# Kernel tuning notes

Measured on AMD Instinct MI355X. Metric: run time of the kernel, lower is better.

Reference implementation:

```python
import math
import jax, jax.numpy as jnp
from jax import lax
import numpy as np

D_MODEL = 1024
BATCH = 32
SEQ = 2048
DEPTH = 2

HEAD_DIM = 64
A_HEADS = 6
IDX_HEADS = 8
IDX_DIM = 64
A_TOPK_MAX = 256
A_Q_BLOCK = 128
B_SLOTS = 4
B_PATTERNS = ((128, 1), (512, 4), (2048, 16))
B_GROUPS = 3
B_PAD = 2048
B_Q_BLOCK = 64
C_HEADS = 6
C_BLOCK = 256
C_TOPK = 3
C_Q_CHUNK = 32
N_BUCKETS = 32
MAX_DISTANCE = 2048
N_BIAS_HEADS = A_HEADS + B_GROUPS * B_SLOTS + C_HEADS
D_FF = 4 * D_MODEL
PLE_DIM = 256
N_BRANCH = 3
ALPHA = (2 * DEPTH) ** 0.25
BETA = (8 * DEPTH) ** -0.25
LN_EPS = 1e-5
NEG = -1e30

IN_WIDTHS = (
    A_HEADS * HEAD_DIM, HEAD_DIM, HEAD_DIM,
    IDX_HEADS * IDX_DIM, IDX_DIM, IDX_HEADS,
    B_GROUPS * B_SLOTS * HEAD_DIM, B_SLOTS * HEAD_DIM, B_SLOTS * HEAD_DIM,
    C_HEADS * HEAD_DIM, C_HEADS * HEAD_DIM, C_HEADS * HEAD_DIM,
)
D_IN = sum(IN_WIDTHS)
SPLIT_POINTS = tuple(int(c) for c in np.cumsum(IN_WIDTHS)[:-1])


def layer_norm(x, g, b):
    xf = x.astype(jnp.float32)
    mu = jnp.mean(xf, axis=-1, keepdims=True)
    var = jnp.mean(jnp.square(xf - mu), axis=-1, keepdims=True)
    return ((xf - mu) * lax.rsqrt(var + LN_EPS) * g + b).astype(x.dtype)


def rel_bucket(dist):
    n = jnp.maximum(dist, 0)
    max_exact = N_BUCKETS // 2
    nf = jnp.maximum(n, 1).astype(jnp.float32)
    large = max_exact + (jnp.log(nf / max_exact) / math.log(MAX_DISTANCE / max_exact)
                         * (N_BUCKETS - max_exact)).astype(jnp.int32)
    large = jnp.minimum(large, N_BUCKETS - 1)
    return jnp.where(n < max_exact, n, large)


def masked_softmax(logits, mask):
    return jax.nn.softmax(jnp.where(mask, logits.astype(jnp.float32), NEG), axis=-1)


def dsa_mixer(q, k, v, iq, ik, iw, bias_tab):
    bsz, s_len = q.shape[0], q.shape[1]
    topk = min(A_TOPK_MAX, s_len // 4)
    scale = HEAD_DIM ** -0.5
    iscale = IDX_DIM ** -0.5
    kpos = jnp.arange(s_len)
    qloc = jnp.arange(A_Q_BLOCK)

    def block(t0):
        qb = lax.dynamic_slice_in_dim(q, t0, A_Q_BLOCK, axis=1)
        iqb = lax.dynamic_slice_in_dim(iq, t0, A_Q_BLOCK, axis=1)
        iwb = lax.dynamic_slice_in_dim(iw, t0, A_Q_BLOCK, axis=1)
        tpos = t0 + qloc
        sc = jnp.einsum('bqhd,bsd->bqhs', iqb, ik) * iscale
        index = jnp.einsum('bqh,bqhs->bqs', iwb, jax.nn.relu(sc)).astype(jnp.float32)
        causal = kpos[None, :] <= tpos[:, None]
        index = jnp.where(causal[None], index, -jnp.inf)
        _, sel = lax.top_k(index, topk)
        ksel = jax.vmap(lambda kb, ib: kb[ib])(k, sel)
        vsel = jax.vmap(lambda vb, ib: vb[ib])(v, sel)
        dist = tpos[None, :, None] - sel
        bias = jnp.moveaxis(bias_tab[rel_bucket(dist)], -1, 2)
        logits = jnp.einsum('bqhd,bqkd->bqhk', qb, ksel).astype(jnp.float32) * scale + bias
        probs = masked_softmax(logits, (dist >= 0)[:, :, None, :])
        return jnp.einsum('bqhk,bqkd->bqhd', probs.astype(v.dtype), vsel)

    starts = jnp.arange(s_len // A_Q_BLOCK) * A_Q_BLOCK
    out = lax.map(block, starts)
    return jnp.moveaxis(out, 0, 1).reshape(bsz, s_len, A_HEADS * HEAD_DIM)


def dilated_mixer(q, k, v, bias_tab):
    bsz, s_len = q.shape[0], q.shape[1]
    scale = HEAD_DIM ** -0.5
    kp = jnp.pad(k, ((0, 0), (B_PAD, 0), (0, 0), (0, 0)))
    vp = jnp.pad(v, ((0, 0), (B_PAD, 0), (0, 0), (0, 0)))
    qloc = jnp.arange(B_Q_BLOCK)

    def block(t0):
        qb = lax.dynamic_slice_in_dim(q, t0, B_Q_BLOCK, axis=1)
        tpos = t0 + qloc
        maxes, denoms, outs = [], [], []
        for g, (win, dil) in enumerate(B_PATTERNS):
            offs = jnp.arange(win // dil + 1) * dil
            kc = lax.dynamic_slice_in_dim(kp, t0 + B_PAD - win, B_Q_BLOCK + win, axis=1)
            vc = lax.dynamic_slice_in_dim(vp, t0 + B_PAD - win, B_Q_BLOCK + win, axis=1)
            lidx = qloc[:, None] + win - offs[None, :]
            kg = kc[:, lidx]
            vg = vc[:, lidx]
            bias = bias_tab[rel_bucket(offs), g * B_SLOTS:(g + 1) * B_SLOTS].T
            logits = jnp.einsum('bqhd,bqjhd->bqhj', qb[:, :, g], kg).astype(jnp.float32) * scale + bias
            valid = (tpos[:, None] - offs[None, :]) >= 0
            logits = jnp.where(valid[None, :, None, :], logits, NEG)
            m = jnp.max(logits, axis=-1, keepdims=True)
            e = jnp.exp(logits - m)
            den = jnp.sum(e, axis=-1, keepdims=True)
            outs.append(jnp.einsum('bqhj,bqjhd->bqhd', (e / den).astype(v.dtype), vg))
            maxes.append(m)
            denoms.append(den)
        m_all = jnp.stack(maxes)
        wts = jnp.stack(denoms) * jnp.exp(m_all - jnp.max(m_all, axis=0, keepdims=True))
        wts = wts / jnp.sum(wts, axis=0, keepdims=True)
        return jnp.sum(wts.astype(v.dtype) * jnp.stack(outs), axis=0)

    starts = jnp.arange(s_len // B_Q_BLOCK) * B_Q_BLOCK
    out = lax.map(block, starts)
    return jnp.moveaxis(out, 0, 1).reshape(bsz, s_len, B_SLOTS * HEAD_DIM)


def moba_mixer(q, k, v, bias_tab):
    bsz, s_len, n_h, dh = q.shape
    scale = dh ** -0.5
    nblk = -(-s_len // C_BLOCK)
    pad = nblk * C_BLOCK - s_len
    kp = jnp.pad(k, ((0, 0), (0, pad), (0, 0), (0, 0)))
    vp = jnp.pad(v, ((0, 0), (0, pad), (0, 0), (0, 0)))
    kb = kp.reshape(bsz, nblk, C_BLOCK, n_h, dh)
    k_mean = jnp.mean(kb, axis=2)
    kbh = jnp.moveaxis(kb, 3, 1)
    vbh = jnp.moveaxis(vp.reshape(bsz, nblk, C_BLOCK, n_h, dh), 3, 1)
    ntop = min(C_TOPK, nblk)
    bi = jnp.arange(bsz)[:, None, None, None]
    hi = jnp.arange(n_h)[None, None, :, None]
    tab_h = bias_tab.T
    kin = jnp.arange(C_BLOCK)
    qloc = jnp.arange(C_Q_CHUNK)

    def chunk(t0):
        qc = lax.dynamic_slice_in_dim(q, t0, C_Q_CHUNK, axis=1)
        tpos = t0 + qloc
        cur = t0 // C_BLOCK
        gate = jnp.einsum('bqhd,bnhd->bqhn', qc, k_mean).astype(jnp.float32)
        gate = jnp.where(jnp.arange(nblk) < cur, gate, -jnp.inf)
        _, sel = lax.top_k(gate, ntop)
        ksel = kbh[bi, hi, sel]
        vsel = vbh[bi, hi, sel]
        dist_sel = tpos[None, :, None, None, None] - (sel[..., None] * C_BLOCK + kin)
        bias_sel = tab_h[hi[..., None], rel_bucket(dist_sel)]
        l_sel = jnp.einsum('bqhd,bqhnkd->bqhnk', qc, ksel).astype(jnp.float32) * scale + bias_sel
        valid_sel = jnp.broadcast_to((sel < cur)[..., None], l_sel.shape)
        kown = lax.dynamic_slice_in_dim(kp, cur * C_BLOCK, C_BLOCK, axis=1)
        vown = lax.dynamic_slice_in_dim(vp, cur * C_BLOCK, C_BLOCK, axis=1)
        dist_own = tpos[:, None] - (cur * C_BLOCK + kin)[None, :]
        bias_own = jnp.moveaxis(bias_tab[rel_bucket(dist_own)], -1, 1)[None]
        l_own = jnp.einsum('bqhd,bkhd->bqhk', qc, kown).astype(jnp.float32) * scale + bias_own
        valid_own = jnp.broadcast_to((dist_own >= 0)[None, :, None, :], l_own.shape)
        n_sel = ntop * C_BLOCK
        logits = jnp.concatenate([l_sel.reshape(bsz, C_Q_CHUNK, n_h, n_sel), l_own], axis=-1)
        mask = jnp.concatenate([valid_sel.reshape(bsz, C_Q_CHUNK, n_h, n_sel), valid_own], axis=-1)
        probs = masked_softmax(logits, mask).astype(v.dtype)
        p_sel = probs[..., :n_sel].reshape(bsz, C_Q_CHUNK, n_h, ntop, C_BLOCK)
        p_own = probs[..., n_sel:]
        return (jnp.einsum('bqhnk,bqhnkd->bqhd', p_sel, vsel)
                + jnp.einsum('bqhk,bkhd->bqhd', p_own, vown))

    starts = jnp.arange(s_len // C_Q_CHUNK) * C_Q_CHUNK
    out = lax.map(chunk, starts)
    return jnp.moveaxis(out, 0, 1).reshape(bsz, s_len, n_h * dh)


def setup_inputs(seed: int = 0) -> dict:
    key = jax.random.key(seed)
    ks = jax.random.split(key, 20)

    def nrm(k, shape, fan_in, gain=1.0):
        return jax.random.normal(k, shape, jnp.float32) * (gain * fan_in ** -0.5)

    def small(k, shape, s=0.02):
        return jax.random.normal(k, shape, jnp.float32) * s

    a_w = A_HEADS * HEAD_DIM
    b_w = B_SLOTS * HEAD_DIM
    c_w = C_HEADS * HEAD_DIM
    return {
        "x": jax.random.normal(ks[0], (BATCH, SEQ, D_MODEL), jnp.float32),
        "p": jax.random.normal(ks[1], (DEPTH, BATCH, SEQ, PLE_DIM), jnp.float32),
        "w_in": nrm(ks[2], (DEPTH, D_MODEL, D_IN), D_MODEL),
        "w_gate": nrm(ks[3], (DEPTH, D_MODEL, N_BRANCH * D_MODEL), D_MODEL),
        "w_br_a": nrm(ks[4], (DEPTH, a_w, D_MODEL), a_w, BETA),
        "w_br_b": nrm(ks[5], (DEPTH, b_w, D_MODEL), b_w, BETA),
        "w_br_c": nrm(ks[6], (DEPTH, c_w, D_MODEL), c_w, BETA),
        "w_out": nrm(ks[7], (DEPTH, D_MODEL, D_MODEL), D_MODEL, BETA),
        "ln1_g": 1.0 + small(ks[8], (DEPTH, D_MODEL)),
        "ln1_b": small(ks[9], (DEPTH, D_MODEL)),
        "w_up": nrm(ks[10], (DEPTH, D_MODEL, D_FF), D_MODEL, BETA),
        "w_down": nrm(ks[11], (DEPTH, D_FF, D_MODEL), D_FF, BETA),
        "w_ple_gate": nrm(ks[12], (DEPTH, D_MODEL, D_MODEL), D_MODEL),
        "w_ple": nrm(ks[13], (DEPTH, PLE_DIM, D_MODEL), PLE_DIM, BETA),
        "ln2_g": 1.0 + small(ks[14], (DEPTH, D_MODEL)),
        "ln2_b": small(ks[15], (DEPTH, D_MODEL)),
        "rel_bias": small(ks[16], (N_BUCKETS, N_BIAS_HEADS), 0.1),
    }


def reference(x, p, w_in, w_gate, w_br_a, w_br_b, w_br_c, w_out, ln1_g, ln1_b,
              w_up, w_down, w_ple_gate, w_ple, ln2_g, ln2_b, rel_bias):
    bsz, s_len, _ = x.shape
    bias_a = rel_bias[:, :A_HEADS]
    bias_b = rel_bias[:, A_HEADS:A_HEADS + B_GROUPS * B_SLOTS]
    bias_c = rel_bias[:, A_HEADS + B_GROUPS * B_SLOTS:]
    for i in range(DEPTH):
        proj = x @ w_in[i]
        aq, ak, av, iq, ik, iw, bq, bk, bv, cq, ck, cv = jnp.split(proj, SPLIT_POINTS, axis=-1)
        o_a = dsa_mixer(aq.reshape(bsz, s_len, A_HEADS, HEAD_DIM), ak, av,
                        iq.reshape(bsz, s_len, IDX_HEADS, IDX_DIM), ik, iw, bias_a)
        o_b = dilated_mixer(bq.reshape(bsz, s_len, B_GROUPS, B_SLOTS, HEAD_DIM),
                            bk.reshape(bsz, s_len, B_SLOTS, HEAD_DIM),
                            bv.reshape(bsz, s_len, B_SLOTS, HEAD_DIM), bias_b)
        o_c = moba_mixer(cq.reshape(bsz, s_len, C_HEADS, HEAD_DIM),
                         ck.reshape(bsz, s_len, C_HEADS, HEAD_DIM),
                         cv.reshape(bsz, s_len, C_HEADS, HEAD_DIM), bias_c)
        gates = jax.nn.sigmoid(x @ w_gate[i]).reshape(bsz, s_len, N_BRANCH, D_MODEL)
        merged = (gates[:, :, 0] * (o_a @ w_br_a[i])
                  + gates[:, :, 1] * (o_b @ w_br_b[i])
                  + gates[:, :, 2] * (o_c @ w_br_c[i]))
        x = layer_norm(ALPHA * x + merged @ w_out[i], ln1_g[i], ln1_b[i])
        h = jnp.square(jax.nn.relu(x @ w_up[i])) @ w_down[i]
        ple = jax.nn.sigmoid(x @ w_ple_gate[i]) * (p[i] @ w_ple[i])
        x = layer_norm(ALPHA * x + h + ple, ln2_g[i], ln2_b[i])
    return x
```

## Files before the change

### kernel.hip

```cpp
#include <hip/hip_runtime.h>
#include <hip/hip_cooperative_groups.h>
#include <cstdio>
namespace cg = cooperative_groups;

#define LAS __attribute__((address_space(3)))
#define DI __device__ __forceinline__
typedef unsigned short bf16_t;
typedef short bf16x8 __attribute__((ext_vector_type(8)));
typedef float f32x2 __attribute__((ext_vector_type(2)));
typedef float f32x4 __attribute__((ext_vector_type(4)));
typedef float f32x16 __attribute__((ext_vector_type(16)));
typedef unsigned u32x2 __attribute__((ext_vector_type(2)));
typedef unsigned u32x4 __attribute__((ext_vector_type(4)));
typedef __bf16 bf2_t __attribute__((ext_vector_type(2)));

constexpr int MTOK = 65536, SEQ = 2048, DM = 1024, NB = 32, DFF = 4096, PLE = 256;
constexpr int RM_LD = 2816;
constexpr int C_AQ = 0, C_AK = 384, C_IQ = 448, C_IK = 960, C_BQ = 1024, C_BK = 1792, C_CQ = 2048, C_CK = 2432;
constexpr int T_ROWS = 768;
constexpr int R_AV = 0, R_BV = 64, R_CV = 320, R_IW = 704;
constexpr int NWIN = 3584;
constexpr float ALPHA = 1.41421356237309515f;
constexpr float LOG2E = 1.44269504088896341f;
constexpr float SC2 = 0.125f * LOG2E;
// ... 2 lines not shown

constexpr size_t WO_IN = 0;
constexpr size_t WO_G = WO_IN + (size_t)NWIN * 1024;
constexpr size_t WO_BA = WO_G + (size_t)3072 * 1024;
constexpr size_t WO_BB = WO_BA + (size_t)1024 * 384;
constexpr size_t WO_BC = WO_BB + (size_t)1024 * 256;
constexpr size_t WO_OUT = WO_BC + (size_t)1024 * 384;
constexpr size_t WO_UP = WO_OUT + (size_t)1024 * 1024;
constexpr size_t WO_DN = WO_UP + (size_t)4096 * 1024;
constexpr size_t WO_PG = WO_DN + (size_t)1024 * 4096;
constexpr size_t WO_PL = WO_PG + (size_t)1024 * 1024;
constexpr size_t W_LAYER = WO_PL + (size_t)1024 * 256;

constexpr size_t WS_WB = 0;
constexpr size_t WS_LUT = WS_WB + 2 * W_LAYER * 2;
constexpr size_t WS_KMEAN = WS_LUT + (size_t)24 * 2048 * 4;
constexpr size_t WS_MASK = WS_KMEAN + (size_t)32 * 6 * 8 * 64 * 4;
constexpr size_t WS_XB = WS_MASK + (size_t)MTOK * 64 * 4;
constexpr size_t WS_PB = WS_XB + (size_t)MTOK * 1024 * 2;
constexpr size_t WS_OABC = WS_PB + (size_t)2 * MTOK * 256 * 2;
constexpr size_t WS_R1 = WS_OABC + (size_t)MTOK * 1024 * 2;
constexpr size_t WS_BAR = WS_R1 + (size_t)MTOK * 4096 * 2;
constexpr size_t WS_STATS = WS_BAR + (size_t)4096 * 4;
constexpr size_t WS_END = WS_STATS + (size_t)MTOK * 2 * 4;

struct Args {
    const float* in[17];
    float* out;
    unsigned char* ws;
    int ph_lo, ph_hi;
};

DI unsigned short f2bf(float f) { unsigned u = __float_as_uint(f); u += 0x7FFFu + ((u >> 16) & 1u); return (unsigned short)(u >> 16); }
DI unsigned pk2(float lo, float hi) { f32x2 v = {lo, hi}; bf2_t b = __builtin_convertvector(v, bf2_t); return __builtin_bit_cast(unsigned, b); }
DI float bf_lo(unsigned w) { return __uint_as_float(w << 16); }
DI float bf_hi(unsigned w) { return __uint_as_float(w & 0xFFFF0000u); }
DI float bf2f(bf16_t b) { return __uint_as_float(((unsigned)b) << 16); }
DI float sigmoidf_(float x) { return __builtin_amdgcn_rcpf(1.0f + __expf(-x)); }
#define MFMA32(a, b, c) __builtin_amdgcn_mfma_f32_32x32x16_bf16((a), (b), (c), 0, 0, 0)

namespace pg8 {
constexpr int BM = 256, BK = 64, HALF = 128, HTB = HALF * BK * 2, NXCD = 8, WGM = 8;
DI int lds_byte(int r, int c) { const int st = (r >> 4) * 2 + (c >> 5), rr = r & 15, cc = c & 31, ob = rr * 64 + cc * 2; return st * 1024 + (ob ^ (((ob >> 9) & 1) << 5)); }
DI void stage_rc(int b, int& R, int& C) { const int st = b / 1024, sb = b % 1024, swz = sb ^ (((sb >> 9) & 1) << 5); R = (st >> 1) * 16 + swz / 64; C = (st & 1) * 32 + (swz % 64) / 2; }
DI int perm32(int rho) { const int n = rho >> 4, i = rho & 15; return 8 * (i >> 2) + 4 * n + (i & 3); }

struct Unit { int pm, pn; };
struct Gemm { const bf16_t* A; const bf16_t* Bt; int lda, ldb, K; };

struct StaticOrder {
    int nM, nN, nwg, G, c;
    DI void init(int nM_, int nN_, int G_, int c_) { nM = nM_; nN = nN_; nwg = nM * nN; G = G_; c = c_; }
    DI bool next(int i, Unit& u) const {
        const long L = (long)i * G + c; if (L >= nwg) return false;
        int wgid = (int)L; { const int q = nwg / NXCD, r = nwg % NXCD, xcd = wgid % NXCD, off = wgid / NXCD; wgid = (xcd < r ? xcd * (q + 1) : r * (q + 1) + (xcd - r) * q) + off; }
        const int nig = WGM * nN, gid = wgid / nig, fm = gid * WGM, gsz = (nM - fm) < WGM ? (nM - fm) : WGM;
        u.pm = fm + ((wgid % nig) % gsz); u.pn = (wgid % nig) / gsz; return true;
    }
};
struct Order3 {
    StaticOrder base;
    DI bool next(int i, Unit& u) const { Unit v; if (!base.next(i / 3, v)) return false; u.pm = v.pm; u.pn = (i % 3) * 4 + v.pn; return true; }
};

template <int ACT  > struct EpiBf16 {
    static constexpr bool PERM = true;
    bf16_t* O; int ldc;
    DI void operator()(const f32x4 (&acc)[2][2][4][2], const Unit& u, int wr, int wc, int fr, int fq) const {
        const int row0 = u.pm * BM + wr * 64 + fr, col0 = u.pn * BM + wc * 32 + 8 * fq;
#pragma unroll
        for (int ai = 0; ai < 2; ++ai)
#pragma unroll
            for (int m = 0; m < 4; ++m) { bf16_t* rowp = O + (size_t)(row0 + ai * HALF + m * 16) * ldc + col0;
#pragma unroll
                for (int bj = 0; bj < 2; ++bj) { f32x4 v0 = acc[ai][bj][m][0], v1 = acc[ai][bj][m][1];
                    if (ACT == 1) {
#pragma unroll
                        for (int j = 0; j < 4; ++j) { float a = fmaxf(v0[j], 0.f), b = fmaxf(v1[j], 0.f); v0[j] = a * a; v1[j] = b * b; } }
                    u32x4 w; w.x = pk2(v0[0], v0[1]); w.y = pk2(v0[2], v0[3]); w.z = pk2(v1[0], v1[1]); w.w = pk2(v1[2], v1[3]);
                    *(u32x4*)(rowp + bj * HALF) = w; } }
    }
};
struct EpiGate {
    static constexpr bool PERM = true;
    const bf16_t* obr; bf16_t* mg;
// ... 53 lines not shown
                for (int ai = 0; ai < 2; ++ai)
#pragma unroll
                    for (int m = 0; m < 4; ++m) {
                        const int row = row0 + ai * HALF + m * 16;
                        const size_t o = (size_t)row * 1024 + col;
                        f32x4 xv = *(const f32x4*)(xin + o);
                        if (LNX) { const f32x2 sm = *(const f32x2*)(stats + 2 * (size_t)row); xv = (xv - sm[0]) * sm[1] * gv + bv; }
                        f32x4 r = acc[ai][bj][m][n] + xv * ALPHA;
                        if (HAS_T) { const u32x2 tv = *(const u32x2*)(T + o); r[0] += bf_lo(tv.x); r[1] += bf_hi(tv.x); r[2] += bf_lo(tv.y); r[3] += bf_hi(tv.y); }
                        *(f32x4*)(y + o) = r; }
            }
    }
};

template <class Epi, class Sched>
DI void gemm_phase(LAS unsigned char* lds, const Gemm g, const Sched& S, const Epi& E, const int tid) {
    const int wid = __builtin_amdgcn_readfirstlane(tid >> 6), lane = tid & 63, wr = wid >> 2, wc = wid & 3, fr = lane & 15, fq = lane >> 4;
    const int K = g.K, nt = K / BK;
    unsigned voffA_, voffB_;
    { int R, C; stage_rc(tid * 16, R, C); const int Rb = Epi::PERM ? ((R & ~31) + perm32(R & 31)) : R;
      voffA_ = (unsigned)(R * g.lda + C) * 2u; voffB_ = (unsigned)(Rb * g.ldb + C) * 2u; }
    const size_t p64offA = (size_t)64 * g.lda * 2, p64offB = (size_t)64 * g.ldb * 2;
    const size_t kstep = (size_t)(BK * 2);
    const size_t hstepA = (size_t)HALF * g.lda * 2, hstepB = (size_t)HALF * g.ldb * 2;
    const size_t tstepA = 2 * hstepA, tstepB = 2 * hstepB;
    const unsigned ldsw = (unsigned)wid * 1024u;
    const int aoff = lds_byte(wr * 64 + fr, fq * 8), boff = lds_byte(wc * 32 + fr, fq * 8);
#define PG8_SA(b, h) (((b) * 2 + (h)) * HTB)
#define PG8_SB(b, h) ((4 + (b) * 2 + (h)) * HTB)
#define PG8_STAGE(bufoff, gbase, voff) do { _Pragma("unroll") for (int _i = 0; _i < 2; ++_i) \
        __builtin_amdgcn_global_load_lds((const unsigned*)((const char*)(gbase) + (size_t)_i * p64##voff + (v##voff##_)), (LAS unsigned*)(lds + (bufoff) + ldsw + _i * 8192), 16, 0, 0); } while (0)
#define PG8_LDA(dst, b, h) do { _Pragma("unroll") for (int m = 0; m < 4; ++m) _Pragma("unroll") for (int k = 0; k < 2; ++k) dst[m][k] = *(const LAS bf16x8*)(lds + PG8_SA(b, h) + aoff + m * 2048 + k * 1024); } while (0)
#define PG8_LDB(dst, b, h) do { _Pragma("unroll") for (int n = 0; n < 2; ++n) _Pragma("unroll") for (int k = 0; k < 2; ++k) dst[n][k] = *(const LAS bf16x8*)(lds + PG8_SB(b, h) + boff + n * 2048 + k * 1024); } while (0)
#define PG8_MMA(ai, bj, At, Bt) do { __builtin_amdgcn_s_setprio(1); _Pragma("unroll") for (int m = 0; m < 4; ++m) _Pragma("unroll") for (int n = 0; n < 2; ++n) _Pragma("unroll") for (int k = 0; k < 2; ++k) \
        acc[ai][bj][m][n] = __builtin_amdgcn_mfma_f32_16x16x32_bf16(Bt[n][k], At[m][k], acc[ai][bj][m][n], 0, 0, 0); __builtin_amdgcn_s_setprio(0); } while (0)
#define PG8_WAIT_V(n) asm volatile("s_waitcnt vmcnt(" #n ")" ::: "memory")
#define PG8_WAIT_L(n) asm volatile("s_waitcnt lgkmcnt(" #n ")" ::: "memory")
#define PG8_BAR __builtin_amdgcn_s_barrier()
#define PG8_SCHED __builtin_amdgcn_sched_barrier(0)
    Unit cur, nxt; int ui = 0;
    if (!S.next(0, cur)) return;
    f32x4 acc[2][2][4][2];
#pragma unroll
    for (int a = 0; a < 2; ++a)
#pragma unroll
        for (int b = 0; b < 2; ++b)
#pragma unroll
            for (int m = 0; m < 4; ++m)
#pragma unroll
                for (int n = 0; n < 2; ++n) acc[a][b][m][n] = (f32x4){0.f, 0.f, 0.f, 0.f};
    bf16x8 At[4][2], B0[2][2], B1[2][2];
    const char* cA = (const char*)g.A + (size_t)cur.pm * tstepA; const char* cB = (const char*)g.Bt + (size_t)cur.pn * tstepB;
    PG8_STAGE(PG8_SB(0, 0), cB, offB); PG8_STAGE(PG8_SA(0, 0), cA, offA); PG8_STAGE(PG8_SB(0, 1), cB + hstepB, offB); PG8_STAGE(PG8_SA(0, 1), cA + hstepA, offA);
    if (wr == 1) PG8_BAR;
    PG8_WAIT_V(4); PG8_BAR;
    PG8_STAGE(PG8_SB(1, 0), cB + kstep, offB); PG8_STAGE(PG8_SA(1, 0), cA + kstep, offA); PG8_STAGE(PG8_SB(1, 1), cB + hstepB + kstep, offB);
    PG8_WAIT_V(6); PG8_BAR;
    for (;;) {
        const bool has_next = S.next(ui + 1, nxt);
        const char* nA = has_next ? (const char*)g.A + (size_t)nxt.pm * tstepA : cA; const char* nB = has_next ? (const char*)g.Bt + (size_t)nxt.pn * tstepB : cB;
        for (int t = 0; t < nt; t += 2) {
            const bool last = (t == nt - 2);
            const char* a1 = cA + (size_t)(t + 1) * kstep;
            const char* a2 = last ? nA : cA + (size_t)(t + 2) * kstep; const char* b2 = last ? nB : cB + (size_t)(t + 2) * kstep;
            const char* a3 = a2 + kstep; const char* b3 = b2 + kstep;
            PG8_LDB(B0, 0, 0); PG8_SCHED; PG8_LDA(At, 0, 0); PG8_STAGE(PG8_SA(1, 1), a1 + hstepA, offA);
            PG8_WAIT_L(8); PG8_BAR; PG8_WAIT_L(0); PG8_MMA(0, 0, At, B0); PG8_BAR; PG8_SCHED;
            PG8_LDB(B1, 0, 1); PG8_STAGE(PG8_SB(0, 0), b2, offB);
            PG8_BAR; PG8_WAIT_L(0); PG8_MMA(0, 1, At, B1); PG8_BAR;
            PG8_LDA(At, 0, 1); PG8_STAGE(PG8_SA(0, 0), a2, offA);
            PG8_BAR; PG8_WAIT_L(0); PG8_MMA(1, 0, At, B0); PG8_BAR; PG8_SCHED;
            PG8_STAGE(PG8_SB(0, 1), b2 + hstepB, offB);
            PG8_WAIT_V(6); PG8_BAR; PG8_MMA(1, 1, At, B1); PG8_BAR;
            PG8_LDB(B0, 1, 0); PG8_SCHED; PG8_LDA(At, 1, 0); PG8_STAGE(PG8_SA(0, 1), a2 + hstepA, offA);
            PG8_WAIT_L(8); PG8_BAR; PG8_WAIT_L(0); PG8_MMA(0, 0, At, B0); PG8_BAR; PG8_SCHED;
            PG8_LDB(B1, 1, 1); PG8_STAGE(PG8_SB(1, 0), b3, offB);
            PG8_BAR; PG8_WAIT_L(0); PG8_MMA(0, 1, At, B1); PG8_BAR;
            PG8_LDA(At, 1, 1); PG8_STAGE(PG8_SA(1, 0), a3, offA);
            PG8_BAR; PG8_WAIT_L(0); PG8_MMA(1, 0, At, B0); PG8_BAR; PG8_SCHED;
            PG8_STAGE(PG8_SB(1, 1), b3 + hstepB, offB);
            PG8_WAIT_V(6); PG8_BAR; PG8_MMA(1, 1, At, B1); PG8_BAR;
        }
        E(acc, cur, wr, wc, fr, fq);
// ... 204 lines not shown
            }
            c += __shfl_xor(c, 32);
            if (h == 0 && c) atomicAdd(&cnt[(31 - bit) * 32 + r], (unsigned)c);
            __syncthreads();
            const unsigned tot = cnt[(31 - bit) * 32 + r];
            if (!done) { if (tot >= 256u) T = cand; if (tot == 256u) done = true; }
            if (__ballot(!done) == 0ull) break;
        }
    }
    if (T < 1u) T = 1u;
#pragma unroll
    for (int jt = 0; jt < 8; ++jt) {
        const int kt = wid + 8 * jt;
        if (kt <= qt) {
            unsigned part = 0u;
#pragma unroll
            for (int i = 0; i < 16; ++i) part |= (key[jt][i] >= T ? 1u : 0u) << (16 * (i >> 3) + 8 * h + (i & 7));
            part |= (unsigned)__shfl_xor((int)part, 32);
            if (h == 0) mask[(size_t)(tok0 + t0 + r) * 64 + kt] = part;
        }
    }
    __syncthreads();
}
DI void phase_a1(const Args& a, unsigned char* shm, const int tid) {
    const bf16_t* prm = (const bf16_t*)(a.ws + WS_R1);
    const bf16_t* prt = prm + (size_t)MTOK * RM_LD;
    unsigned* mask = (unsigned*)(a.ws + WS_MASK);
    float* kmean = (float*)(a.ws + WS_KMEAN);
    for (int k = 0;; ++k) { int b, qt; if (!task_map(k, b, qt)) break; a1_task(shm, prm, prt, mask, b, qt, tid); }
    for (int j = 2048 + blockIdx.x; j < 2048 + 192; j += gridDim.x) {
        {
            const int id = (j - 2048) * 8 + (tid >> 6), lane = tid & 63;
            const int b = id / 48, hd = (id >> 3) % 6, n = id & 7;
            const bf16_t* p = prm + (size_t)(b * SEQ + n * 256) * RM_LD + C_CK + hd * 64 + lane;
            float s = 0.f;
            for (int t = 0; t < 256; ++t) s += bf2f(p[(size_t)t * RM_LD]);
            kmean[(size_t)((b * 6 + hd) * 8 + n) * 64 + lane] = s * (1.0f / 256.0f);
        }
    }
}

struct AttnSt { float m, l; f32x16 o0, o1; };
struct AttnCtx {
    LAS unsigned char* wl;
    const float* lut;
    const bf16_t* kg;
    const bf16_t* vg;
    unsigned koff[4], voff[4];
    int kfo[4], vfo[2][2];
};
DI void attn_dma(const AttnCtx& c, int kt) {
    const char* kb = (const char*)(c.kg + (size_t)(kt * 32) * RM_LD);
    const char* vb = (const char*)(c.vg + kt * 32);
#pragma unroll
    for (int j = 0; j < 4; ++j) __builtin_amdgcn_global_load_lds((const unsigned*)(kb + c.koff[j]), (LAS unsigned*)(c.wl + 8192 + j * 1024), 16, 0, 0);
#pragma unroll
    for (int j = 0; j < 4; ++j) __builtin_amdgcn_global_load_lds((const unsigned*)(vb + c.voff[j]), (LAS unsigned*)(c.wl + 12288 + j * 1024), 16, 0, 0);
}
template <int MODE, bool UNI>
DI void attn_compute(const bf16x8 (&qf)[4], const bf16x8 (&kf)[4], const bf16x8 (&vf)[2][2], int kt, int d00, const float* lut, float ubias, AttnSt& st,
                     unsigned W, int win, int dmask, bool lane_sel) {
    const int s0 = kt * 32;
    f32x16 sx;
#pragma unroll
    for (int i = 0; i < 16; ++i) sx[i] = 0.f;
#pragma unroll
    for (int ks = 0; ks < 4; ++ks) sx = MFMA32(kf[ks], qf[ks], sx);
    const int d0 = d00 - s0;
    float sv[16]; float mx = NEGF;
#pragma unroll
    for (int i = 0; i < 16; ++i) {
        const int ci = 16 * (i >> 3) + (i & 7);
        const int dist = d0 - ci;
        bool v;
        if (MODE == 0) v = ((W >> ci) & 1u) != 0u;
        else if (MODE == 1) v = ((unsigned)dist <= (unsigned)win) && ((dist & dmask) == 0);
        else if (MODE == 2) v = lane_sel;
        else v = dist >= 0;
        const float bias = UNI ? ubias : lut[dist & 2047];
        float s = fmaf(sx[i], SC2, bias);
        s = v ? s : NEGF;
        sv[i] = s; mx = fmaxf(mx, s);
    }
    mx = fmaxf(mx, __shfl_xor(mx, 32));
    const float mnew = fmaxf(st.m, mx);
    const float msafe = (mnew > -1e29f) ? mnew : 0.f;
    if (__ballot(mnew > st.m) != 0ull) {
        const float alpha = __builtin_amdgcn_exp2f(st.m - msafe);
        st.l *= alpha; st.m = mnew;
#pragma unroll
        for (int i = 0; i < 16; ++i) { st.o0[i] *= alpha; st.o1[i] *= alpha; }
    }
    float ps = 0.f; float p[16];
#pragma unroll
    for (int i = 0; i < 16; ++i) { const float e = __builtin_amdgcn_exp2f(sv[i] - msafe); p[i] = e; ps += e; }
    st.l += ps;
    u32x4 w0, w1;
    w0.x = pk2(p[0], p[1]); w0.y = pk2(p[2], p[3]); w0.z = pk2(p[4], p[5]); w0.w = pk2(p[6], p[7]);
    w1.x = pk2(p[8], p[9]); w1.y = pk2(p[10], p[11]); w1.z = pk2(p[12], p[13]); w1.w = pk2(p[14], p[15]);
    const bf16x8 pf0 = __builtin_bit_cast(bf16x8, w0), pf1 = __builtin_bit_cast(bf16x8, w1);
    st.o0 = MFMA32(vf[0][0], pf0, st.o0); st.o0 = MFMA32(vf[0][1], pf1, st.o0);
    st.o1 = MFMA32(vf[1][0], pf0, st.o1); st.o1 = MFMA32(vf[1][1], pf1, st.o1);
// ... 68 lines not shown
    }
}

DI void load_lut(float* lut, const float* glut, int col, int lane) {
    __builtin_amdgcn_fence(__ATOMIC_ACQ_REL, "wavefront");
#pragma unroll
    for (int k = 0; k < 8; ++k) *(f32x4*)(lut + k * 256 + lane * 4) = *(const f32x4*)(glut + (size_t)col * 2048 + k * 256 + lane * 4);
    __builtin_amdgcn_fence(__ATOMIC_ACQ_REL, "wavefront");
    __builtin_amdgcn_wave_barrier();
}

DI void attn_job(const Args& a, unsigned char* wsh, LAS unsigned char* wl, int type, int b, int qt, int hd, const int tid) {
    const int lane = tid & 63, r = lane & 31, h = lane >> 5;
    const bf16_t* prm = (const bf16_t*)(a.ws + WS_R1);
    const bf16_t* prt = prm + (size_t)MTOK * RM_LD;
    const float* glut = (const float*)(a.ws + WS_LUT);
    const unsigned* mask = (const unsigned*)(a.ws + WS_MASK);
    const float* kmean = (const float*)(a.ws + WS_KMEAN);
    bf16_t* oabc = (bf16_t*)(a.ws + WS_OABC);
    float* lut = (float*)wsh;
    const int t0 = qt * 32, tok0 = b * SEQ;
    const int d00 = t0 + r - 8 * h, h8 = 8 * h;
    const unsigned* maskrow = mask + (size_t)(tok0 + t0 + r) * 64;
    AttnCtx c; c.wl = wl; c.lut = lut;
#pragma unroll
    for (int j = 0; j < 4; ++j) {
        const int rk = 8 * j + (lane >> 3), ck = (lane & 7) ^ ((rk >> 1) & 7);
        c.koff[j] = (unsigned)(pi_row(rk) * RM_LD + ck * 8) * 2u;
        const int rv = 16 * j + (lane >> 2), cv = (lane & 3) ^ ((rv >> 2) & 3);
        c.voff[j] = (unsigned)(rv * MTOK + cv * 8) * 2u;
        c.kfo[j] = r * 128 + (((2 * j + h) ^ ((r >> 1) & 7)) * 16);
    }
#pragma unroll
    for (int mt = 0; mt < 2; ++mt)
#pragma unroll
        for (int s = 0; s < 2; ++s) c.vfo[mt][s] = (32 * mt + r) * 64 + (((2 * s + h) ^ ((r >> 2) & 3)) * 16);
    AttnSt st; st.m = NEGF; st.l = 0.f;
#pragma unroll
    for (int i = 0; i < 16; ++i) { st.o0[i] = 0.f; st.o1[i] = 0.f; }
    const int ng = (type == 1) ? 3 : 1;
    int ocol = 0;
    for (int g = 0; g < ng; ++g) {
        int qcol, kcol, vrow, bcol;
        if (type == 0) { qcol = C_AQ + hd * 64; kcol = C_AK; vrow = R_AV; bcol = hd; ocol = hd * 64; }
        else if (type == 1) { qcol = C_BQ + (g * 4 + hd) * 64; kcol = C_BK + hd * 64; vrow = R_BV + hd * 64; bcol = 6 + g * 4 + hd; ocol = 384 + hd * 64; }
        else { qcol = C_CQ + hd * 64; kcol = C_CK + hd * 64; vrow = R_CV + hd * 64; bcol = 18 + hd; ocol = 640 + hd * 64; }
        load_lut(lut, glut, bcol, lane);
        bf16x8 qf[4];
        const bf16_t* qp = prm + (size_t)(tok0 + t0 + r) * RM_LD + qcol + 8 * h;
#pragma unroll
        for (int ks = 0; ks < 4; ++ks) qf[ks] = *(const bf16x8*)(qp + 16 * ks);
        c.kg = prm + (size_t)tok0 * RM_LD + kcol;
        c.vg = prt + (size_t)vrow * MTOK + tok0;
        if (type == 0) {
            attn_range<0>(c, qf, 0, qt, t0, d00, st, maskrow, h8, 0, 0, false);
        } else if (type == 1) {
            const int win = (g == 0) ? 128 : (g == 1 ? 512 : 2048), dmask = (g == 0) ? 0 : (g == 1 ? 3 : 15);
            int lo = t0 - win; if (lo < 0) lo = 0;
            attn_range<1>(c, qf, lo >> 5, qt, t0, d00, st, maskrow, h8, win, dmask, false);
        } else {
            const int cur = qt >> 3;
            float gate[7];
            const float* km = kmean + (size_t)((b * 6 + hd) * 8) * 64 + 8 * h;
// ... 10 lines not shown
                    }
                    s += __shfl_xor(s, 32);
                } else s = -__builtin_inff();
                gate[n] = s;
            }
            unsigned sel = 0u;
#pragma unroll
            for (int rd = 0; rd < 3; ++rd) {
                float bv = -__builtin_inff(); int bi = -1;
#pragma unroll
                for (int n = 0; n < 7; ++n) if (gate[n] > bv) { bv = gate[n]; bi = n; }
                if (bi >= 0) sel |= 1u << bi;
#pragma unroll
                for (int n = 0; n < 7; ++n) if (n == bi) gate[n] = -__builtin_inff();
            }
            for (int n = 0; n < cur; ++n) {
                const bool ls = ((sel >> n) & 1u) != 0u;
                if (__ballot(ls) == 0ull) continue;
                attn_range<2>(c, qf, n * 8, n * 8 + 7, t0, d00, st, maskrow, h8, 0, 0, ls);
            }
            attn_range<3>(c, qf, cur * 8, qt, t0, d00, st, maskrow, h8, 0, 0, false);
        }
    }
    const float lt = st.l + __shfl_xor(st.l, 32);
    const float inv = 1.0f / lt;
    bf16_t* op = oabc + (size_t)(tok0 + t0 + r) * 1024 + ocol + 4 * h;
#pragma unroll
    for (int g4 = 0; g4 < 4; ++g4) {
        u32x2 w;
        w.x = pk2(st.o0[4 * g4] * inv, st.o0[4 * g4 + 1] * inv); w.y = pk2(st.o0[4 * g4 + 2] * inv, st.o0[4 * g4 + 3] * inv);
        *(u32x2*)(op + 8 * g4) = w;
        w.x = pk2(st.o1[4 * g4] * inv, st.o1[4 * g4 + 1] * inv); w.y = pk2(st.o1[4 * g4 + 2] * inv, st.o1[4 * g4 + 3] * inv);
        *(u32x2*)(op + 32 + 8 * g4) = w;
    }
}
DI void phase_attn(const Args& a, unsigned char* shm, const int tid) {
    const int wid = __builtin_amdgcn_readfirstlane(tid >> 6);
    unsigned char* wsh = shm + wid * 16384;
    LAS unsigned char* wl = (LAS unsigned char*)shm + wid * 16384;
    for (int it = 0;; ++it) {
        int b, qt; if (!task_map(it, b, qt)) break;
        const int role = (wid + it) & 7;
        if (role < 6) { attn_job(a, wsh, wl, 0, b, qt, role, tid); attn_job(a, wsh, wl, 2, b, qt, role, tid); }
        else { attn_job(a, wsh, wl, 1, b, qt, role - 6, tid); attn_job(a, wsh, wl, 1, b, qt, role - 4, tid); }
    }
}

#define XB_TMO      128
#define XB_XCNT(j)  (256  + 64 * (j))
#define XB_XSUB(j)  (1280 + 64 * (j))
#define XB_XGEN(j)  (2304 + 64 * (j))
#define XB_TOP      3328
#define XB_TOPGEN   3392
#define XCD_BAR_WORDS 3456
#define XB_SPIN_CAP (1u << 20)
DI unsigned xb_ld(unsigned* p)              { return __hip_atomic_load(p, __ATOMIC_RELAXED, __HIP_MEMORY_SCOPE_AGENT); }
DI unsigned xb_add(unsigned* p, unsigned v) { return __hip_atomic_fetch_add(p, v, __ATOMIC_RELAXED, __HIP_MEMORY_SCOPE_AGENT); }
// ... 54 lines not shown
    const int ph_lo = a_.ph_lo, ph_hi = a_.ph_hi;
    const int wave_id = __builtin_amdgcn_readfirstlane(threadIdx.x >> 6);
    XcdBarrier xbar;
    { volatile LAS unsigned* st = (volatile LAS unsigned*)(lds + 131072);
      if (threadIdx.x == 0) { st[0] = 0u; st[1] = 0u; }
      __syncthreads();
      xbar.bar = (unsigned*)(a_.ws + WS_BAR); xbar.x = xb_xcc_id(); xbar.st = st;
      if (threadIdx.x == 0) (void)xb_add(&xbar.bar[XB_XCNT(xbar.x)], 1u); }
    for (int phx = 2 * ph_lo; phx < 2 * ph_hi; ++phx) {
        const int ph = phx >> 1;
        if (phx & 1) { const bool rep = (PROBE_REP == -1) ? (ph == 0) : (ph > 0 && (ph - 1) % 9 == PROBE_REP); if (!rep) continue; }
        const Args& a = a_;
        int tid = wave_id * 64 + (int)__builtin_amdgcn_mbcnt_hi(~0u, __builtin_amdgcn_mbcnt_lo(~0u, 0u)); asm volatile("" : "+v"(tid));
        bf16_t* xb = (bf16_t*)(a.ws + WS_XB);
        bf16_t* r1 = (bf16_t*)(a.ws + WS_R1);
        bf16_t* oabc = (bf16_t*)(a.ws + WS_OABC);
        float* stats = (float*)(a.ws + WS_STATS);
        if (ph == 0) phase_convert(a, shm, tid);
        else {
            const int l = (ph - 1) / 9, sp = (ph - 1) % 9;
            const bf16_t* w = (const bf16_t*)(a.ws + WS_WB) + (size_t)l * W_LAYER;
            const float* xin = (l == 0) ? a.in[0] : a.out;
            if (sp == 0) {
                { pg8::Gemm g{xb, w + WO_IN, 1024, 1024, 1024}; pg8::StaticOrder S; S.init(256, 11, G, c); pg8::EpiBf16<0> E{r1, RM_LD}; pg8::gemm_phase(lds, g, S, E, tid); }
                { pg8::Gemm g{w + WO_IN + (size_t)RM_LD * 1024, xb, 1024, 1024, 1024}; pg8::StaticOrder S; S.init(3, 256, G, c); pg8::EpiBf16<0> E{r1 + (size_t)MTOK * RM_LD, MTOK}; pg8::gemm_phase(lds, g, S, E, tid); }
            } else if (sp == 1) phase_a1(a, shm, tid);
            else if (sp == 2) phase_attn(a, shm, tid);
            else if (sp == 3) {
                pg8::StaticOrder S; S.init(256, 4, G, c);
                { pg8::Gemm g{oabc, w + WO_BA, 1024, 384, 384}; pg8::EpiBf16<0> E{r1, 3072}; pg8::gemm_phase(lds, g, S, E, tid); }
                { pg8::Gemm g{oabc + 384, w + WO_BB, 1024, 256, 256}; pg8::EpiBf16<0> E{r1 + 1024, 3072}; pg8::gemm_phase(lds, g, S, E, tid); }
                { pg8::Gemm g{oabc + 640, w + WO_BC, 1024, 384, 384}; pg8::EpiBf16<0> E{r1 + 2048, 3072}; pg8::gemm_phase(lds, g, S, E, tid); }
                { pg8::Gemm g{xb, w + WO_G, 1024, 1024, 1024}; pg8::Order3 S3; S3.base = S; pg8::EpiGate E{r1, r1 + (size_t)MTOK * 3072}; pg8::gemm_phase(lds, g, S3, E, tid); }
            } else if (sp == 4) {
                pg8::Gemm g{r1 + (size_t)MTOK * 3072, w + WO_OUT, 1024, 1024, 1024}; pg8::StaticOrder S; S.init(256, 4, G, c);
                if (l == 0) { pg8::EpiRes<false, false> E{xin, a.out, nullptr, nullptr, nullptr, nullptr}; pg8::gemm_phase(lds, g, S, E, tid); }
                else { pg8::EpiRes<false, true> E{xin, a.out, nullptr, stats, a.in[14], a.in[15]}; pg8::gemm_phase(lds, g, S, E, tid); }
            } else if (sp == 5) phase_ln<false>(a.out, xb, stats, a.in[8] + l * 1024, a.in[9] + l * 1024, tid);
            else if (sp == 6) {
                { pg8::Gemm g{xb, w + WO_UP, 1024, 1024, 1024}; pg8::StaticOrder S; S.init(256, 16, G, c); pg8::EpiBf16<1> E{r1, 4096}; pg8::gemm_phase(lds, g, S, E, tid); }
                pg8::StaticOrder S; S.init(256, 4, G, c);
                { pg8::Gemm g{(const bf16_t*)(a.ws + WS_PB) + (size_t)l * MTOK * 256, w + WO_PL, 256, 256, 256}; pg8::EpiBf16<0> E{oabc, 1024}; pg8::gemm_phase(lds, g, S, E, tid); }
                { pg8::Gemm g{xb, w + WO_PG, 1024, 1024, 1024}; pg8::EpiT1 E{oabc}; pg8::gemm_phase(lds, g, S, E, tid); }
            } else if (sp == 7) {
                pg8::Gemm g{r1, w + WO_DN, 4096, 4096, 4096}; pg8::StaticOrder S; S.init(256, 4, G, c);
                pg8::EpiRes<true, true> E{a.out, a.out, oabc, stats, a.in[8] + l * 1024, a.in[9] + l * 1024}; pg8::gemm_phase(lds, g, S, E, tid);
            } else { if (l == 0) phase_ln<false>(a.out, xb, stats, a.in[14], a.in[15], tid); else phase_ln<true>(a.out, xb, stats, a.in[14] + 1024, a.in[15] + 1024, tid); }
        }
        if (phx + 1 < 2 * ph_hi) { if (ph == 0) grid.sync(); else xcd_barrier(xbar, tid); }
    }
}

#ifndef N_LAUNCH_MODE
#define N_LAUNCH_MODE 1
#endif
extern "C" void kernel_launch(void* const* d_in, const int* in_sizes, int n_in, void* d_out, int out_size, void* d_ws, size_t ws_size, hipStream_t stream) {
    static int grid = 0;
    if (grid == 0) {
        if (n_in != 17 || out_size != MTOK * DM || ws_size < WS_END) { fprintf(stderr, "kernel_launch: unexpected shapes (n_in %d out %d ws %zu need %zu)\n", n_in, out_size, ws_size, (size_t)WS_END); grid = -1; return; }
        int dev = 0, cus = 0, per_cu = 0;
        hipGetDevice(&dev);
        hipDeviceGetAttribute(&cus, hipDeviceAttributeMultiprocessorCount, dev);
        if (hipFuncSetAttribute((const void*)mega_fwd, hipFuncAttributeMaxDynamicSharedMemorySize, LDS_BYTES) != hipSuccess) { fprintf(stderr, "kernel_launch: hipFuncSetAttribute failed\n"); grid = -1; return; }
        hipOccupancyMaxActiveBlocksPerMultiprocessor(&per_cu, (const void*)mega_fwd, 512, LDS_BYTES);
        if (per_cu < 1) { fprintf(stderr, "kernel_launch: occupancy query says %d\n", per_cu); per_cu = 1; }
        (void)hipGetLastError();
        grid = cus * per_cu;
    }
// ... 18 lines not shown
```

Baseline: 9.405 ms.

## Split the dilation-16 window into dense strided jobs and merge partial softmax

The (2048,16) dilated query group is removed from the main attention loop, which scanned all keys and masked out fifteen of every sixteen. It is now computed separately in phase_a1 as dense attention over stride-16 subsequences, using a transposed V copy produced by an extra projection GEMM and a strided K row step. Partial outputs plus max and sum are written to a new workspace buffer and merged into the remaining groups' softmax state. This adds a GEMM, an extra fp32 workspace round trip, more load in phase_a1, and a new mask mode with scaled bias distances.

```diff
diff --git a/kernel.hip b/kernel.hip
--- a/kernel.hip
+++ b/kernel.hip
@@ -48,7 +48,9 @@
 constexpr size_t WS_R1 = WS_OABC + (size_t)MTOK * 1024 * 2;
 constexpr size_t WS_BAR = WS_R1 + (size_t)MTOK * 4096 * 2;
 constexpr size_t WS_STATS = WS_BAR + (size_t)4096 * 4;
-constexpr size_t WS_END = WS_STATS + (size_t)MTOK * 2 * 4;
+constexpr size_t WS_G2 = WS_STATS + (size_t)MTOK * 2 * 4;
+constexpr size_t WS_END = WS_G2 + (size_t)MTOK * 4 * 68 * 4;
+constexpr size_t WS_VT16 = WS_R1 + ((size_t)MTOK * RM_LD + (size_t)T_ROWS * MTOK) * 2;
 
 struct Args {
     const float* in[17];
@@ -71,8 +73,8 @@
 DI void stage_rc(int b, int& R, int& C) { const int st = b / 1024, sb = b % 1024, swz = sb ^ (((sb >> 9) & 1) << 5); R = (st >> 1) * 16 + swz / 64; C = (st & 1) * 32 + (swz % 64) / 2; }
 DI int perm32(int rho) { const int n = rho >> 4, i = rho & 15; return 8 * (i >> 2) + 4 * n + (i & 3); }
 
-struct Unit { int pm, pn; };
-struct Gemm { const bf16_t* A; const bf16_t* Bt; int lda, ldb, K; };
+struct Unit { int pm, pn; long bofs; };
+struct Gemm { const bf16_t* A; const bf16_t* Bt; int lda, ldb, K; long hsB; };
 
 struct StaticOrder {
     int nM, nN, nwg, G, c;
@@ -81,12 +83,16 @@
         const long L = (long)i * G + c; if (L >= nwg) return false;
         int wgid = (int)L; { const int q = nwg / NXCD, r = nwg % NXCD, xcd = wgid % NXCD, off = wgid / NXCD; wgid = (xcd < r ? xcd * (q + 1) : r * (q + 1) + (xcd - r) * q) + off; }
         const int nig = WGM * nN, gid = wgid / nig, fm = gid * WGM, gsz = (nM - fm) < WGM ? (nM - fm) : WGM;
-        u.pm = fm + ((wgid % nig) % gsz); u.pn = (wgid % nig) / gsz; return true;
-    }
+        u.pm = fm + ((wgid % nig) % gsz); u.pn = (wgid % nig) / gsz; u.bofs = -1; return true;
+    }
+};
+struct OrderVT16 {
+    int G, c;
+    DI bool next(int i, Unit& u) const { const int L = i * G + c; if (L >= 256) return false; u.pm = 0; u.pn = L; u.bofs = ((long)((L >> 3) * 2048 + 2 * (L & 7)) * 1024) * 2; return true; }
 };
 struct Order3 {
     StaticOrder base;
-    DI bool next(int i, Unit& u) const { Unit v; if (!base.next(i / 3, v)) return false; u.pm = v.pm; u.pn = (i % 3) * 4 + v.pn; return true; }
+    DI bool next(int i, Unit& u) const { Unit v; if (!base.next(i / 3, v)) return false; u.pm = v.pm; u.pn = (i % 3) * 4 + v.pn; u.bofs = -1; return true; }
 };
 
 template <int ACT  > struct EpiBf16 {
@@ -186,7 +192,7 @@
       voffA_ = (unsigned)(R * g.lda + C) * 2u; voffB_ = (unsigned)(Rb * g.ldb + C) * 2u; }
     const size_t p64offA = (size_t)64 * g.lda * 2, p64offB = (size_t)64 * g.ldb * 2;
     const size_t kstep = (size_t)(BK * 2);
-    const size_t hstepA = (size_t)HALF * g.lda * 2, hstepB = (size_t)HALF * g.ldb * 2;
+    const size_t hstepA = (size_t)HALF * g.lda * 2, hstepB = g.hsB > 0 ? (size_t)g.hsB : (size_t)HALF * g.ldb * 2;
     const size_t tstepA = 2 * hstepA, tstepB = 2 * hstepB;
     const unsigned ldsw = (unsigned)wid * 1024u;
     const int aoff = lds_byte(wr * 64 + fr, fq * 8), boff = lds_byte(wc * 32 + fr, fq * 8);
@@ -214,7 +220,7 @@
 #pragma unroll
                 for (int n = 0; n < 2; ++n) acc[a][b][m][n] = (f32x4){0.f, 0.f, 0.f, 0.f};
     bf16x8 At[4][2], B0[2][2], B1[2][2];
-    const char* cA = (const char*)g.A + (size_t)cur.pm * tstepA; const char* cB = (const char*)g.Bt + (size_t)cur.pn * tstepB;
+    const char* cA = (const char*)g.A + (size_t)cur.pm * tstepA; const char* cB = (const char*)g.Bt + (cur.bofs >= 0 ? (size_t)cur.bofs : (size_t)cur.pn * tstepB);
     PG8_STAGE(PG8_SB(0, 0), cB, offB); PG8_STAGE(PG8_SA(0, 0), cA, offA); PG8_STAGE(PG8_SB(0, 1), cB + hstepB, offB); PG8_STAGE(PG8_SA(0, 1), cA + hstepA, offA);
     if (wr == 1) PG8_BAR;
     PG8_WAIT_V(4); PG8_BAR;
@@ -222,7 +228,7 @@
     PG8_WAIT_V(6); PG8_BAR;
     for (;;) {
         const bool has_next = S.next(ui + 1, nxt);
-        const char* nA = has_next ? (const char*)g.A + (size_t)nxt.pm * tstepA : cA; const char* nB = has_next ? (const char*)g.Bt + (size_t)nxt.pn * tstepB : cB;
+        const char* nA = has_next ? (const char*)g.A + (size_t)nxt.pm * tstepA : cA; const char* nB = has_next ? (const char*)g.Bt + (nxt.bofs >= 0 ? (size_t)nxt.bofs : (size_t)nxt.pn * tstepB) : cB;
         for (int t = 0; t < nt; t += 2) {
             const bool last = (t == nt - 2);
             const char* a1 = cA + (size_t)(t + 1) * kstep;
@@ -473,6 +479,7 @@
     }
     __syncthreads();
 }
+DI void g2_job(const Args& a, unsigned char* wsh, LAS unsigned char* wl, int b, int slot, int cls, int it, const int tid);
 DI void phase_a1(const Args& a, unsigned char* shm, const int tid) {
     const bf16_t* prm = (const bf16_t*)(a.ws + WS_R1);
     const bf16_t* prt = prm + (size_t)MTOK * RM_LD;
@@ -489,7 +496,19 @@
             kmean[(size_t)((b * 6 + hd) * 8 + n) * 64 + lane] = s * (1.0f / 256.0f);
         }
     }
-}
+    __syncthreads();
+    {
+        const int wid = __builtin_amdgcn_readfirstlane(tid >> 6);
+        unsigned char* wsh = shm + wid * 16384;
+        LAS unsigned char* wl = (LAS unsigned char*)shm + wid * 16384;
+        for (int j = blockIdx.x; j < 1024; j += gridDim.x) {
+            const int id = j * 8 + wid;
+            g2_job(a, wsh, wl, id >> 8, (id >> 6) & 3, (id >> 2) & 15, id & 3, tid);
+        }
+    }
+    __syncthreads();
+}
+
 
 struct AttnSt { float m, l; f32x16 o0, o1; };
 struct AttnCtx {
@@ -499,9 +518,10 @@
     const bf16_t* vg;
     unsigned koff[4], voff[4];
     int kfo[4], vfo[2][2];
+    int krs;
 };
 DI void attn_dma(const AttnCtx& c, int kt) {
-    const char* kb = (const char*)(c.kg + (size_t)(kt * 32) * RM_LD);
+    const char* kb = (const char*)(c.kg + (size_t)(kt * 32 * c.krs) * RM_LD);
     const char* vb = (const char*)(c.vg + kt * 32);
 #pragma unroll
     for (int j = 0; j < 4; ++j) __builtin_amdgcn_global_load_lds((const unsigned*)(kb + c.koff[j]), (LAS unsigned*)(c.wl + 8192 + j * 1024), 16, 0, 0);
@@ -528,7 +548,7 @@
         else if (MODE == 1) v = ((unsigned)dist <= (unsigned)win) && ((dist & dmask) == 0);
         else if (MODE == 2) v = lane_sel;
         else v = dist >= 0;
-        const float bias = UNI ? ubias : lut[dist & 2047];
+        const float bias = UNI ? ubias : lut[((MODE == 4) ? dist * 16 : dist) & 2047];
         float s = fmaf(sx[i], SC2, bias);
         s = v ? s : NEGF;
         sv[i] = s; mx = fmaxf(mx, s);
@@ -643,7 +663,7 @@
     const int t0 = qt * 32, tok0 = b * SEQ;
     const int d00 = t0 + r - 8 * h, h8 = 8 * h;
     const unsigned* maskrow = mask + (size_t)(tok0 + t0 + r) * 64;
-    AttnCtx c; c.wl = wl; c.lut = lut;
+    AttnCtx c; c.wl = wl; c.lut = lut; c.krs = 1;
 #pragma unroll
     for (int j = 0; j < 4; ++j) {
         const int rk = 8 * j + (lane >> 3), ck = (lane & 7) ^ ((rk >> 1) & 7);
@@ -659,7 +679,7 @@
     AttnSt st; st.m = NEGF; st.l = 0.f;
 #pragma unroll
     for (int i = 0; i < 16; ++i) { st.o0[i] = 0.f; st.o1[i] = 0.f; }
-    const int ng = (type == 1) ? 3 : 1;
+    const int ng = (type == 1) ? 2 : 1;
     int ocol = 0;
     for (int g = 0; g < ng; ++g) {
         int qcol, kcol, vrow, bcol;
@@ -716,7 +736,20 @@
             attn_range<3>(c, qf, cur * 8, qt, t0, d00, st, maskrow, h8, 0, 0, false);
         }
     }
-    const float lt = st.l + __shfl_xor(st.l, 32);
+    float lt = st.l + __shfl_xor(st.l, 32);
+    if (type == 1) {
+        const float* pp = (const float*)(a.ws + WS_G2) + ((size_t)(tok0 + t0 + r) * 4 + hd) * 68;
+        const f32x2 ml = *(const f32x2*)(pp + 64);
+        const float mn = fmaxf(st.m, ml[0]);
+        const float a1 = __builtin_amdgcn_exp2f(st.m - mn), a2 = __builtin_amdgcn_exp2f(ml[0] - mn);
+        lt = lt * a1 + ml[1] * a2;
+#pragma unroll
+        for (int g4 = 0; g4 < 4; ++g4) {
+            const f32x4 p0 = *(const f32x4*)(pp + 8 * g4 + 4 * h), p1 = *(const f32x4*)(pp + 32 + 8 * g4 + 4 * h);
+#pragma unroll
+            for (int e = 0; e < 4; ++e) { st.o0[4 * g4 + e] = st.o0[4 * g4 + e] * a1 + p0[e] * a2; st.o1[4 * g4 + e] = st.o1[4 * g4 + e] * a1 + p1[e] * a2; }
+        }
+    }
     const float inv = 1.0f / lt;
     bf16_t* op = oabc + (size_t)(tok0 + t0 + r) * 1024 + ocol + 4 * h;
 #pragma unroll
@@ -727,6 +760,50 @@
         w.x = pk2(st.o1[4 * g4] * inv, st.o1[4 * g4 + 1] * inv); w.y = pk2(st.o1[4 * g4 + 2] * inv, st.o1[4 * g4 + 3] * inv);
         *(u32x2*)(op + 32 + 8 * g4) = w;
     }
+}
+DI void g2_job(const Args& a, unsigned char* wsh, LAS unsigned char* wl, int b, int slot, int cls, int it, const int tid) {
+    const int lane = tid & 63, r = lane & 31, h = lane >> 5;
+    const bf16_t* prm = (const bf16_t*)(a.ws + WS_R1);
+    const bf16_t* vt16 = (const bf16_t*)(a.ws + WS_VT16);
+    const float* glut = (const float*)(a.ws + WS_LUT);
+    float* lut = (float*)wsh;
+    const int tok0 = b * SEQ;
+    const int d00 = 32 * it + r - 8 * h;
+    AttnCtx c; c.wl = wl; c.lut = lut; c.krs = 16;
+#pragma unroll
+    for (int j = 0; j < 4; ++j) {
+        const int rk = 8 * j + (lane >> 3), ck = (lane & 7) ^ ((rk >> 1) & 7);
+        c.koff[j] = (unsigned)(pi_row(rk) * 16 * RM_LD + ck * 8) * 2u;
+        const int rv = 16 * j + (lane >> 2), cv = (lane & 3) ^ ((rv >> 2) & 3);
+        c.voff[j] = (unsigned)(rv * MTOK + cv * 8) * 2u;
+        c.kfo[j] = r * 128 + (((2 * j + h) ^ ((r >> 1) & 7)) * 16);
+    }
+#pragma unroll
+    for (int mt = 0; mt < 2; ++mt)
+#pragma unroll
+        for (int s = 0; s < 2; ++s) c.vfo[mt][s] = (32 * mt + r) * 64 + (((2 * s + h) ^ ((r >> 2) & 3)) * 16);
+    AttnSt st; st.m = NEGF; st.l = 0.f;
+#pragma unroll
+    for (int i = 0; i < 16; ++i) { st.o0[i] = 0.f; st.o1[i] = 0.f; }
+    load_lut(lut, glut, 6 + 2 * 4 + slot, lane);
+    const int tq = tok0 + cls + 16 * (32 * it + r);
+    bf16x8 qf[4];
+    const bf16_t* qp = prm + (size_t)tq * RM_LD + C_BQ + (2 * 4 + slot) * 64 + 8 * h;
+#pragma unroll
+    for (int ks = 0; ks < 4; ++ks) qf[ks] = *(const bf16x8*)(qp + 16 * ks);
+    c.kg = prm + (size_t)(tok0 + cls) * RM_LD + C_BK + slot * 64;
+    c.vg = vt16 + (size_t)(slot * 64) * MTOK + tok0 + cls * 128;
+    attn_range<4>(c, qf, 0, it, 0, d00, st, nullptr, 0, 0, 0, false);
+    const float lt = st.l + __shfl_xor(st.l, 32);
+    float* pp = (float*)(a.ws + WS_G2) + ((size_t)tq * 4 + slot) * 68;
+#pragma unroll
+    for (int g4 = 0; g4 < 4; ++g4) {
+        f32x4 p0, p1;
+#pragma unroll
+        for (int e = 0; e < 4; ++e) { p0[e] = st.o0[4 * g4 + e]; p1[e] = st.o1[4 * g4 + e]; }
+        *(f32x4*)(pp + 8 * g4 + 4 * h) = p0; *(f32x4*)(pp + 32 + 8 * g4 + 4 * h) = p1;
+    }
+    if (h == 0) { f32x2 ml = {st.m, lt}; *(f32x2*)(pp + 64) = ml; }
 }
 DI void phase_attn(const Args& a, unsigned char* shm, const int tid) {
     const int wid = __builtin_amdgcn_readfirstlane(tid >> 6);
@@ -827,28 +904,29 @@
             const bf16_t* w = (const bf16_t*)(a.ws + WS_WB) + (size_t)l * W_LAYER;
             const float* xin = (l == 0) ? a.in[0] : a.out;
             if (sp == 0) {
-                { pg8::Gemm g{xb, w + WO_IN, 1024, 1024, 1024}; pg8::StaticOrder S; S.init(256, 11, G, c); pg8::EpiBf16<0> E{r1, RM_LD}; pg8::gemm_phase(lds, g, S, E, tid); }
-                { pg8::Gemm g{w + WO_IN + (size_t)RM_LD * 1024, xb, 1024, 1024, 1024}; pg8::StaticOrder S; S.init(3, 256, G, c); pg8::EpiBf16<0> E{r1 + (size_t)MTOK * RM_LD, MTOK}; pg8::gemm_phase(lds, g, S, E, tid); }
+                { pg8::Gemm g{xb, w + WO_IN, 1024, 1024, 1024, 0}; pg8::StaticOrder S; S.init(256, 11, G, c); pg8::EpiBf16<0> E{r1, RM_LD}; pg8::gemm_phase(lds, g, S, E, tid); }
+                { pg8::Gemm g{w + WO_IN + (size_t)RM_LD * 1024, xb, 1024, 1024, 1024, 0}; pg8::StaticOrder S; S.init(3, 256, G, c); pg8::EpiBf16<0> E{r1 + (size_t)MTOK * RM_LD, MTOK}; pg8::gemm_phase(lds, g, S, E, tid); }
+                { pg8::Gemm g{w + WO_IN + (size_t)2880 * 1024, xb, 1024, 16 * 1024, 1024, 2048}; pg8::OrderVT16 S{G, c}; pg8::EpiBf16<0> E{(bf16_t*)(a.ws + WS_VT16), MTOK}; pg8::gemm_phase(lds, g, S, E, tid); }
             } else if (sp == 1) phase_a1(a, shm, tid);
             else if (sp == 2) phase_attn(a, shm, tid);
             else if (sp == 3) {
                 pg8::StaticOrder S; S.init(256, 4, G, c);
-                { pg8::Gemm g{oabc, w + WO_BA, 1024, 384, 384}; pg8::EpiBf16<0> E{r1, 3072}; pg8::gemm_phase(lds, g, S, E, tid); }
-                { pg8::Gemm g{oabc + 384, w + WO_BB, 1024, 256, 256}; pg8::EpiBf16<0> E{r1 + 1024, 3072}; pg8::gemm_phase(lds, g, S, E, tid); }
-                { pg8::Gemm g{oabc + 640, w + WO_BC, 1024, 384, 384}; pg8::EpiBf16<0> E{r1 + 2048, 3072}; pg8::gemm_phase(lds, g, S, E, tid); }
-                { pg8::Gemm g{xb, w + WO_G, 1024, 1024, 1024}; pg8::Order3 S3; S3.base = S; pg8::EpiGate E{r1, r1 + (size_t)MTOK * 3072}; pg8::gemm_phase(lds, g, S3, E, tid); }
+                { pg8::Gemm g{oabc, w + WO_BA, 1024, 384, 384, 0}; pg8::EpiBf16<0> E{r1, 3072}; pg8::gemm_phase(lds, g, S, E, tid); }
+                { pg8::Gemm g{oabc + 384, w + WO_BB, 1024, 256, 256, 0}; pg8::EpiBf16<0> E{r1 + 1024, 3072}; pg8::gemm_phase(lds, g, S, E, tid); }
+                { pg8::Gemm g{oabc + 640, w + WO_BC, 1024, 384, 384, 0}; pg8::EpiBf16<0> E{r1 + 2048, 3072}; pg8::gemm_phase(lds, g, S, E, tid); }
+                { pg8::Gemm g{xb, w + WO_G, 1024, 1024, 1024, 0}; pg8::Order3 S3; S3.base = S; pg8::EpiGate E{r1, r1 + (size_t)MTOK * 3072}; pg8::gemm_phase(lds, g, S3, E, tid); }
             } else if (sp == 4) {
-                pg8::Gemm g{r1 + (size_t)MTOK * 3072, w + WO_OUT, 1024, 1024, 1024}; pg8::StaticOrder S; S.init(256, 4, G, c);
+                pg8::Gemm g{r1 + (size_t)MTOK * 3072, w + WO_OUT, 1024, 1024, 1024, 0}; pg8::StaticOrder S; S.init(256, 4, G, c);
                 if (l == 0) { pg8::EpiRes<false, false> E{xin, a.out, nullptr, nullptr, nullptr, nullptr}; pg8::gemm_phase(lds, g, S, E, tid); }
                 else { pg8::EpiRes<false, true> E{xin, a.out, nullptr, stats, a.in[14], a.in[15]}; pg8::gemm_phase(lds, g, S, E, tid); }
             } else if (sp == 5) phase_ln<false>(a.out, xb, stats, a.in[8] + l * 1024, a.in[9] + l * 1024, tid);
             else if (sp == 6) {
-                { pg8::Gemm g{xb, w + WO_UP, 1024, 1024, 1024}; pg8::StaticOrder S; S.init(256, 16, G, c); pg8::EpiBf16<1> E{r1, 4096}; pg8::gemm_phase(lds, g, S, E, tid); }
+                { pg8::Gemm g{xb, w + WO_UP, 1024, 1024, 1024, 0}; pg8::StaticOrder S; S.init(256, 16, G, c); pg8::EpiBf16<1> E{r1, 4096}; pg8::gemm_phase(lds, g, S, E, tid); }
                 pg8::StaticOrder S; S.init(256, 4, G, c);
-                { pg8::Gemm g{(const bf16_t*)(a.ws + WS_PB) + (size_t)l * MTOK * 256, w + WO_PL, 256, 256, 256}; pg8::EpiBf16<0> E{oabc, 1024}; pg8::gemm_phase(lds, g, S, E, tid); }
-                { pg8::Gemm g{xb, w + WO_PG, 1024, 1024, 1024}; pg8::EpiT1 E{oabc}; pg8::gemm_phase(lds, g, S, E, tid); }
+                { pg8::Gemm g{(const bf16_t*)(a.ws + WS_PB) + (size_t)l * MTOK * 256, w + WO_PL, 256, 256, 256, 0}; pg8::EpiBf16<0> E{oabc, 1024}; pg8::gemm_phase(lds, g, S, E, tid); }
+                { pg8::Gemm g{xb, w + WO_PG, 1024, 1024, 1024, 0}; pg8::EpiT1 E{oabc}; pg8::gemm_phase(lds, g, S, E, tid); }
             } else if (sp == 7) {
-                pg8::Gemm g{r1, w + WO_DN, 4096, 4096, 4096}; pg8::StaticOrder S; S.init(256, 4, G, c);
+                pg8::Gemm g{r1, w + WO_DN, 4096, 4096, 4096, 0}; pg8::StaticOrder S; S.init(256, 4, G, c);
                 pg8::EpiRes<true, true> E{a.out, a.out, oabc, stats, a.in[8] + l * 1024, a.in[9] + l * 1024}; pg8::gemm_phase(lds, g, S, E, tid);
             } else { if (l == 0) phase_ln<false>(a.out, xb, stats, a.in[14], a.in[15], tid); else phase_ln<true>(a.out, xb, stats, a.in[14] + 1024, a.in[15] + 1024, tid); }
         }
```

Result: faster. 9.154 ms (-2.7%).
